# Kernel optimization log

Measured on AMD Instinct MI355X. Metric: run time of the kernel, lower is better.

Reference implementation:

```python
import jax, jax.numpy as jnp
from jax import lax
import numpy as np


D_MODEL = 2048
BATCH = 4
SEQ = 2048
DEPTH = 4

GRID_W = 64
CTX_LEN = 256
F32 = jnp.float32

N_BRANCH = 4
RMS_EPS = 1e-6
CONV_DIM = 512
CONV_WIDTH = 31
LN_EPS = 1e-5
SSD_HEADS = 12
SSD_HEAD_DIM = 64
SSD_DIM = SSD_HEADS * SSD_HEAD_DIM
SSD_GROUPS = 4
SSD_STATE = 128
SSD_CONV = 5
SSD_CHUNK = 128
SSD_XBC = SSD_DIM + 2 * SSD_GROUPS * SSD_STATE
SSD_IN = SSD_DIM + SSD_XBC + 2 * SSD_HEADS
FOURIER_GROUPS = 4
FOURIER_GROUP_DIM = 128
FOURIER_DIM = FOURIER_GROUPS * FOURIER_GROUP_DIM
RWKV_HEADS = 8
RWKV_HEAD_DIM = 64
RWKV_DIM = RWKV_HEADS * RWKV_HEAD_DIM
DECAY_LORA = 64
ICL_LORA = 64
GATE_LORA = 128
GN_EPS = 64e-5
RWKV_IN = 3 * RWKV_DIM + 2 * DECAY_LORA + ICL_LORA + GATE_LORA
RWKV_OFFSETS = [RWKV_DIM, 2 * RWKV_DIM, 3 * RWKV_DIM, 3 * RWKV_DIM + DECAY_LORA, 3 * RWKV_DIM + 2 * DECAY_LORA, 3 * RWKV_DIM + 2 * DECAY_LORA + ICL_LORA]
REC_IN = SSD_IN + RWKV_IN
IN_OFFSETS = [SSD_IN, REC_IN, REC_IN + 2 * CONV_DIM, REC_IN + 2 * CONV_DIM + FOURIER_DIM]
IN_DIM = REC_IN + 2 * CONV_DIM + FOURIER_DIM + N_BRANCH * D_MODEL
D_FF = 4 * D_MODEL


def rms_norm(v, g):
    vf = v.astype(F32)
    y = vf * lax.rsqrt(jnp.mean(vf * vf, axis=-1, keepdims=True) + RMS_EPS)
    return (y * g.astype(F32)).astype(v.dtype)


def layer_norm(v, g, b, eps):
    vf = v.astype(F32)
    mu = jnp.mean(vf, axis=-1, keepdims=True)
    var = jnp.mean(jnp.square(vf - mu), axis=-1, keepdims=True)
    return ((vf - mu) * lax.rsqrt(var + eps) * g.astype(F32) + b.astype(F32)).astype(v.dtype)


def _flip(t):
    return jnp.flip(t, axis=1)


def dwconv1d(v, w, bias):
    k, ch = w.shape
    y = lax.conv_general_dilated(v, w.astype(v.dtype)[:, None, :], (1,), [((k - 1) // 2, k // 2)],
                                 dimension_numbers=('NWC', 'WIO', 'NWC'), feature_group_count=ch)
    return y + bias.astype(v.dtype)


def token_shift(v):
    z = jnp.zeros_like(v[:, :1])
    prev = jnp.concatenate([z, v[:, :-1]], axis=1)
    nxt = jnp.concatenate([v[:, 1:], z], axis=1)
    return 0.5 * (prev + nxt) - v


def to_cols(t, rows):
    b, l, ch = t.shape
    return t.reshape(b, rows, GRID_W, ch).transpose(0, 2, 1, 3).reshape(b, l, ch)


def to_rows(t, rows):
    b, l, ch = t.shape
    return t.reshape(b, GRID_W, rows, ch).transpose(0, 2, 1, 3).reshape(b, l, ch)


def segsum(a):
    t = a.shape[-1]
    cs = jnp.cumsum(a, axis=-1)
    diff = cs[..., :, None] - cs[..., None, :]
    return jnp.where(jnp.tril(jnp.ones((t, t), dtype=bool)), diff, -jnp.inf)


def ssd_scan(xs, dt, A, Bm, Cm, h0, need_y):
    b, l, nh, p = xs.shape
    g, n = Bm.shape[2], Bm.shape[3]
    r = nh // g
    c, q = l // SSD_CHUNK, SSD_CHUNK
    xd = (xs * dt[..., None]).reshape(b, c, q, g, r, p)
    a = (dt * A).reshape(b, c, q, g, r)
    a_cs = jnp.cumsum(a, axis=2)
    Bc = Bm.reshape(b, c, q, g, n)
    decay_s = jnp.exp(a_cs[:, :, -1:] - a_cs)
    states = jnp.einsum('bcsgn,bcsgrp->bcgrpn', Bc, xd * decay_s[..., None])
    states = jnp.concatenate([h0.reshape(b, 1, g, r, p, n), states], axis=1)
    chunk_tot = jnp.pad(a_cs[:, :, -1], ((0, 0), (1, 0), (0, 0), (0, 0))).transpose(0, 2, 3, 1)
    decay_c = jnp.exp(segsum(chunk_tot))
    states = jnp.einsum('bgrzc,bcgrpn->bzgrpn', decay_c, states)
    final = states[:, -1].reshape(b, nh, p, n)
    if not need_y:
        return None, final
    Cc = Cm.reshape(b, c, q, g, n)
    L = jnp.exp(segsum(a.transpose(0, 3, 4, 1, 2)))
    CB = jnp.einsum('bclgn,bcsgn->bgcls', Cc, Bc)
    y_diag = jnp.einsum('bgrcls,bcsgrp->bclgrp', CB[:, :, None] * L, xd)
    y_off = jnp.einsum('bclgn,bcgrpn->bclgrp', Cc, states[:, :-1]) * jnp.exp(a_cs)[..., None]
    return (y_diag + y_off).reshape(b, l, nh, p), final


def ssd_branch(u, uc, ctx_out, conv_w, conv_b, A_log, dt_bias, D_skip, norm_g, w_out):
    A = -jnp.exp(A_log.astype(F32))
    dtb = dt_bias.astype(F32)
    Dsk = D_skip.astype(F32)[:, None]

    def prep(v):
        b, l, _ = v.shape
        z, xbc, dt = jnp.split(v, [SSD_DIM, SSD_DIM + SSD_XBC], axis=-1)
        xbc = jax.nn.silu(dwconv1d(xbc, conv_w, conv_b)).astype(F32)
        xs, Bm, Cm = jnp.split(xbc, [SSD_DIM, SSD_DIM + SSD_GROUPS * SSD_STATE], axis=-1)
        xs = xs.reshape(b, l, SSD_HEADS, SSD_HEAD_DIM)
        Bm = Bm.reshape(b, l, SSD_GROUPS, SSD_STATE)
        Cm = Cm.reshape(b, l, SSD_GROUPS, SSD_STATE)
        dt = jax.nn.softplus(dt.astype(F32).reshape(b, l, 2, SSD_HEADS) + dtb)
        return z, xs, Bm, Cm, dt

    def run(v, h0f, h0b, need_y):
        z, xs, Bm, Cm, dt = prep(v)
        yf, sf = ssd_scan(xs, dt[:, :, 0], A[0], Bm, Cm, h0f, need_y)
        yb, sb = ssd_scan(_flip(xs), _flip(dt[:, :, 1]), A[1], _flip(Bm), _flip(Cm), h0b, need_y)
        if not need_y:
            return None, sf, sb
        y = yf + _flip(yb) + Dsk * xs
        y = y.reshape(z.shape).astype(z.dtype) * jax.nn.silu(z)
        return rms_norm(y, norm_g) @ w_out, sf, sb

    h0 = jnp.zeros((u.shape[0], SSD_HEADS, SSD_HEAD_DIM, SSD_STATE), F32)
    yc, sf, sb = run(uc, h0, h0, ctx_out)
    y, _, _ = run(u, sf, sb, True)
    return y, yc


def rwkv7_scan(r, w, k, v, kk, ka, S0, readout):
    def step(S, inp):
        r_t, w_t, k_t, v_t, kk_t, ka_t = inp
        sa = jnp.einsum('bhvk,bhk->bhv', S, -kk_t)
        S = S * w_t[:, :, None, :] + sa[..., None] * ka_t[:, :, None, :] + v_t[..., None] * k_t[:, :, None, :]
        y = jnp.einsum('bhvk,bhk->bhv', S, r_t) if readout else None
        return S, y
    seq = tuple(jnp.moveaxis(t, 1, 0) for t in (r, w, k, v, kk, ka))
    S, ys = lax.scan(step, S0, seq)
    return (jnp.moveaxis(ys, 0, 1) if readout else None), S


def rwkv_branch(u, uc, rows, ctx_out, mu, w0, w2, a0, a2, g2, k_k, k_a, r_k, ln_g, ln_b, w_out):
    def prep(v):
        b, l, _ = v.shape
        v = v + token_shift(v) * mu
        r, k, vv, wf, wb, al, gl = jnp.split(v, RWKV_OFFSETS, axis=-1)
        heads = lambda t: t.astype(F32).reshape(b, l, RWKV_HEADS, RWKV_HEAD_DIM)

        def decay(lo, d):
            wl = -jax.nn.softplus(-(w0[d] + jnp.tanh(lo) @ w2[d])) - 0.5
            return heads(jnp.exp(-jnp.exp(wl.astype(F32))))
        a = jax.nn.sigmoid(a0 + al @ a2)
        kk = heads(k * k_k)
        kk = kk * lax.rsqrt(jnp.sum(kk * kk, axis=-1, keepdims=True) + 1e-12)
        kmod = heads(k * (1 + (a - 1) * k_a))
        g = jax.nn.sigmoid(gl) @ g2
        return heads(r), decay(wf, 0), decay(wb, 1), kmod, heads(vv), kk, kk * heads(a), g

    def run(v, S0f, S0b, need_y):
        b, l, _ = v.shape
        r, wf, wb, k, vv, kk, ka, g = prep(v)
        yf, Sf = rwkv7_scan(r, wf, k, vv, kk, ka, S0f, need_y)
        yb, Sb = rwkv7_scan(*(_flip(t) for t in (r, wb, k, vv, kk, ka)), S0b, need_y)
        if not need_y:
            return None, Sf, Sb
        y = yf + _flip(yb)
        m = jnp.mean(y, axis=-1, keepdims=True)
        var = jnp.mean(jnp.square(y - m), axis=-1, keepdims=True)
        y = ((y - m) * lax.rsqrt(var + GN_EPS)).reshape(b, l, RWKV_DIM) * ln_g + ln_b
        bonus = (jnp.sum(r * k * r_k, axis=-1, keepdims=True) * vv).reshape(b, l, RWKV_DIM)
        return ((y + bonus) * g).astype(v.dtype), Sf, Sb

    S0 = jnp.zeros((u.shape[0], RWKV_HEADS, RWKV_HEAD_DIM, RWKV_HEAD_DIM), F32)
    oc, Sf, Sb = run(uc, S0, S0, ctx_out)
    o, _, _ = run(to_cols(u, rows), Sf, Sb, True)
    y = to_rows(o, rows) @ w_out
    yc = oc @ w_out if ctx_out else None
    return y, yc


def conformer_branch(u, seg, conv_w, conv_b, ln_g, ln_b, w_out):
    b, l, _ = u.shape
    val, gate = jnp.split(u, 2, axis=-1)
    v = (val * jax.nn.sigmoid(gate)).reshape(-1, seg, CONV_DIM)
    v = dwconv1d(v, conv_w, conv_b).reshape(b, l, CONV_DIM)
    v = layer_norm(v, ln_g, ln_b, LN_EPS)
    return jax.nn.silu(v) @ w_out


def fourier_branch(u, w_out):
    b, l, _ = u.shape
    uf = u.astype(F32).reshape(b, l, FOURIER_GROUPS, FOURIER_GROUP_DIM)
    y = jnp.fft.fftn(uf, axes=(1, 3), norm='ortho').real
    return y.reshape(b, l, FOURIER_DIM).astype(u.dtype) @ w_out


def gated_merge(gate_pre, branches, w_o):
    b, l, _ = gate_pre.shape
    gates = jax.nn.sigmoid(gate_pre).reshape(b, l, N_BRANCH, D_MODEL)
    m = gates[:, :, 0] * branches[0]
    for i in range(1, N_BRANCH):
        m = m + gates[:, :, i] * branches[i]
    return m @ w_o


def hybrid_mixer(h, hc, rows, ctx_out, w_in, conv_p, ssd_p, fourier_out, rwkv_p, w_o):
    u = h @ w_in
    uc = hc @ (w_in if ctx_out else w_in[:, :REC_IN])
    u_ssd, u_rwkv, u_conv, u_fft, u_gate = jnp.split(u, IN_OFFSETS, axis=-1)
    uc_ssd, uc_rwkv = uc[..., :SSD_IN], uc[..., SSD_IN:REC_IN]
    p_ssd, pc_ssd = ssd_branch(u_ssd, uc_ssd, ctx_out, *ssd_p)
    p_rwkv, pc_rwkv = rwkv_branch(u_rwkv, uc_rwkv, rows, ctx_out, *rwkv_p)
    p_conv = conformer_branch(u_conv, GRID_W, *conv_p)
    p_fft = fourier_branch(u_fft, fourier_out)
    y = gated_merge(u_gate, (p_conv, p_ssd, p_fft, p_rwkv), w_o)
    if not ctx_out:
        return y, None
# ... rest of the reference not shown
```

## Files before the change

### kernel.hip

```cpp
#include <hip/hip_runtime.h>
#include <cstdio>
#include <cstdint>
namespace pg8 {
#define PG8_LAS __attribute__((address_space(3)))
typedef unsigned short bf16_t;
typedef short bf16x8 __attribute__((ext_vector_type(8)));
typedef float f32x4 __attribute__((ext_vector_type(4)));
typedef unsigned u32x4 __attribute__((ext_vector_type(4)));
constexpr int BM = 256, BK = 64, HALF = 128, HTB = HALF * BK * 2  , STAGE_BYTES = 8 * HTB, NXCD = 8, WGM = 8;

__host__ __device__ __forceinline__ int lds_byte(int r, int c) { const int st = (r >> 4) * 2 + (c >> 5), rr = r & 15, cc = c & 31, ob = rr * 64 + cc * 2; return st * 1024 + (ob ^ (((ob >> 9) & 1) << 5)); }
__host__ __device__ __forceinline__ void stage_rc(int b, int& R, int& C) { const int st = b / 1024, sb = b % 1024, swz = sb ^ (((sb >> 9) & 1) << 5); R = (st >> 1) * 16 + swz / 64; C = (st & 1) * 32 + (swz % 64) / 2; }
__host__ __device__ __forceinline__ int perm32(int rho) { const int n = rho >> 4, i = rho & 15; return 8 * (i >> 2) + 4 * n + (i & 3); }

struct Unit { int pm, pn, kind; };
struct Gemm { const bf16_t* A; const bf16_t* Bt; int M, N, K; };

struct StaticOrder {
    int nM, nN, nwg, G, c;
    __host__ __device__ void init(int M, int N, int G_, int c_) { nM = M / BM; nN = N / BM; nwg = nM * nN; G = G_; c = c_; }
    __host__ __device__ bool next(int i, Unit& u) const {
        const long L = (long)i * G + c; if (L >= nwg) return false;
        int wgid = (int)L; { const int q = nwg / NXCD, r = nwg % NXCD, xcd = wgid % NXCD, off = wgid / NXCD; wgid = (xcd < r ? xcd * (q + 1) : r * (q + 1) + (xcd - r) * q) + off; }
        const int nig = WGM * nN, gid = wgid / nig, fm = gid * WGM, gsz = (nM - fm) < WGM ? (nM - fm) : WGM;
// ... 205 lines not shown
        } else if (kind == 1) { const int b = u.pn >> 1; pitch = 2304; base = O0 + (size_t)(b * 2048 + u.pm * 256) * 2304 + 1280 + (u.pn & 1) * 256; }
        else if (kind == 2) { const int b = u.pn >> 1; pitch = 2304; base = O0 + (size_t)(8192 + b * 256) * 2304 + 1280 + (u.pn & 1) * 256; }
        else { pitch = 8192; base = O0 + (size_t)(u.pm * 256) * 8192 + u.pn * 256; }
        const int r0 = wr * 64 + fr, cl = wc * 32 + 8 * fq;
#pragma unroll
        for (int ai = 0; ai < 2; ++ai)
#pragma unroll
            for (int m = 0; m < 4; ++m) { bf16_t* rowp = base + (size_t)(r0 + ai * HALF + m * 16) * pitch + cl;
#pragma unroll
                for (int bj = 0; bj < 2; ++bj) { f32x4 v0 = acc[ai][bj][m][0], v1 = acc[ai][bj][m][1];
                    if (kind == 3) { v0 = __builtin_elementwise_max(v0, (f32x4){0.f, 0.f, 0.f, 0.f}); v1 = __builtin_elementwise_max(v1, (f32x4){0.f, 0.f, 0.f, 0.f}); v0 = v0 * v0; v1 = v1 * v1; }
                    *(u32x4*)(rowp + bj * HALF) = pack8(v0, v1); } }
    }
};
struct EpiChain {
    static constexpr bool PERM = true, AFTER_DRAIN = false, HOOK = true;
    const bf16_t* G; int ldg; bf16_t* Mo;
    __device__ __forceinline__ void khook(f32x4 (&acc)[2][2][4][2], const Unit& u, int t, int wr, int wc, int fr, int fq) const {
        if (t != 8 && t != 20 && t != 28) return;
        const int i = (t == 8) ? 0 : (t == 20 ? 1 : 2);
        int row0 = u.pm * BM + wr * 64 + fr; const int col0 = u.pn * BM + wc * 32 + 8 * fq + i * 2048;
        asm volatile("" : "+v"(row0));
#pragma unroll
        for (int ai = 0; ai < 2; ++ai)
#pragma unroll
            for (int m = 0; m < 4; ++m) { const bf16_t* gp = G + (size_t)(row0 + ai * HALF + m * 16) * ldg + col0;
#pragma unroll
                for (int bj = 0; bj < 2; ++bj) { const u32x4 g = *(const u32x4*)(gp + bj * HALF), h = *(const u32x4*)(gp + bj * HALF + 2048);
                    const unsigned gw[4] = {g.x, g.y, g.z, g.w}, hw[4] = {h.x, h.y, h.z, h.w};
#pragma unroll
                    for (int e2 = 0; e2 < 4; ++e2) { const float r0 = fmaxf(bflo(gw[e2]), 1e-6f) * __builtin_amdgcn_rcpf(fmaxf(bflo(hw[e2]), 1e-6f)), r1 = fmaxf(bfhi(gw[e2]), 1e-6f) * __builtin_amdgcn_rcpf(fmaxf(bfhi(hw[e2]), 1e-6f));
                        acc[ai][bj][m][e2 >> 1][(e2 & 1) * 2] *= r0; acc[ai][bj][m][e2 >> 1][(e2 & 1) * 2 + 1] *= r1; } }
                asm volatile("" ::: "memory"); }
    }
    __device__ __forceinline__ void operator()(const f32x4 (&acc)[2][2][4][2], const Unit& u, int wr, int wc, int fr, int fq) const {
        const int row0 = u.pm * BM + wr * 64 + fr, col0 = u.pn * BM + wc * 32 + 8 * fq;
#pragma unroll
        for (int ai = 0; ai < 2; ++ai)
#pragma unroll
            for (int m = 0; m < 4; ++m) { const size_t row = (size_t)(row0 + ai * HALF + m * 16);
#pragma unroll
                for (int bj = 0; bj < 2; ++bj) { const int col = col0 + bj * HALF;
                    const u32x4 g = *(const u32x4*)(G + row * ldg + col + 3 * 2048);
                    const f32x4 v0 = acc[ai][bj][m][0] * (f32x4){fmaxf(bflo(g.x), 1e-6f), fmaxf(bfhi(g.x), 1e-6f), fmaxf(bflo(g.y), 1e-6f), fmaxf(bfhi(g.y), 1e-6f)};
                    const f32x4 v1 = acc[ai][bj][m][1] * (f32x4){fmaxf(bflo(g.z), 1e-6f), fmaxf(bfhi(g.z), 1e-6f), fmaxf(bflo(g.w), 1e-6f), fmaxf(bfhi(g.w), 1e-6f)};
                    *(u32x4*)(Mo + row * 2048 + col) = pack8(v0, v1); } }
    }
};
struct EpiF32 {
    static constexpr bool PERM = true, AFTER_DRAIN = false, HOOK = false;
    bf16_t* C; float* YC;
    __device__ __forceinline__ void operator()(const f32x4 (&acc)[2][2][4][2], const Unit& u, int wr, int wc, int fr, int fq) const {
        const int row0 = u.pm * BM + wr * 64 + fr, col0 = u.pn * BM + wc * 32 + 8 * fq;
        if (u.kind == 0) {
#pragma unroll
            for (int ai = 0; ai < 2; ++ai)
#pragma unroll
                for (int m = 0; m < 4; ++m) { bf16_t* rowp = C + (size_t)(row0 + ai * HALF + m * 16) * 2048 + col0;
#pragma unroll
                    for (int bj = 0; bj < 2; ++bj) *(u32x4*)(rowp + bj * HALF) = pack8(acc[ai][bj][m][0], acc[ai][bj][m][1]); }
        } else {
            float* base = YC + (size_t)(u.kind - 1) * 1024 * 2048 + (size_t)(row0 - 8192) * 2048 + col0;
#pragma unroll
            for (int ai = 0; ai < 2; ++ai)
#pragma unroll
                for (int m = 0; m < 4; ++m) { float* rowp = base + (size_t)(ai * HALF + m * 16) * 2048;
#pragma unroll
                    for (int bj = 0; bj < 2; ++bj) { *(f32x4*)(rowp + bj * HALF) = acc[ai][bj][m][0]; *(f32x4*)(rowp + bj * HALF + 4) = acc[ai][bj][m][1]; } }
        }
// ... 42 lines not shown
constexpr size_t OFF_XBC = 1004 * MiB;
constexpr size_t OFF_DTA = 1036 * MiB;
constexpr size_t OFF_YSSD = 1038 * MiB;
constexpr size_t OFF_RW = 1092 * MiB, RW_ARR = 18 * MiB;
constexpr size_t OFF_RCH = OFF_RW;
constexpr size_t OFF_RSC = 1254 * MiB;
constexpr size_t OFF_YRW = 1255 * MiB;
constexpr size_t OFF_MBUF = 1291 * MiB;
constexpr size_t OFF_M = 1363 * MiB;
constexpr size_t OFF_Y = 1399 * MiB;
constexpr size_t OFF_WLT = 1471 * MiB;
constexpr size_t OFF_YC = 1473 * MiB;
constexpr size_t WS_END = 1537 * MiB;
constexpr int CW_Q = 8192;
constexpr int CW_BAR = 4096;
constexpr int RING_BYTES = 131072, MISC_OFF = RING_BYTES + 320, LDS_BYTES = 147456;

__device__ __forceinline__ float bf2f(unsigned short b) { return __uint_as_float((unsigned)b << 16); }
__device__ __forceinline__ float bflo(unsigned u) { return __uint_as_float(u << 16); }
__device__ __forceinline__ float bfhi(unsigned u) { return __uint_as_float(u & 0xffff0000u); }
__device__ __forceinline__ unsigned f2bf(float f) { unsigned u = __builtin_bit_cast(unsigned, f); return (u + 0x7fffu + ((u >> 16) & 1u)) >> 16; }
typedef __bf16 bf16x2_t __attribute__((ext_vector_type(2)));
__device__ __forceinline__ unsigned pk2(float lo, float hi) { const bf16x2_t r = __builtin_convertvector((f32x2){lo, hi}, bf16x2_t); return __builtin_bit_cast(unsigned, r); }
__device__ __forceinline__ float sigmoidf_(float x) { return 1.f / (1.f + __expf(-x)); }
__device__ __forceinline__ float siluf_(float x) { return x / (1.f + __expf(-x)); }
__device__ __forceinline__ float softplusf_(float x) { return fmaxf(x, 0.f) + log1pf(__expf(-fabsf(x))); }
template <int CTRL> __device__ __forceinline__ float dpp_add(float x) { return x + __int_as_float(__builtin_amdgcn_update_dpp(0, __float_as_int(x), CTRL, 0xf, 0xf, true)); }
__device__ __forceinline__ float sum8(float x) { x = dpp_add<0xB1>(x); x = dpp_add<0x4E>(x); x = dpp_add<0x141>(x); return x; }
__device__ __forceinline__ float row16_sum(float x) { x = sum8(x); x = dpp_add<0x140>(x); return x; }
__device__ __forceinline__ float wave_sum(float v) {
    const float r = row16_sum(v);
    return (__int_as_float(__builtin_amdgcn_readlane(__float_as_int(r), 0)) + __int_as_float(__builtin_amdgcn_readlane(__float_as_int(r), 16))) +
           (__int_as_float(__builtin_amdgcn_readlane(__float_as_int(r), 32)) + __int_as_float(__builtin_amdgcn_readlane(__float_as_int(r), 48)));
}
#define LDS_WAIT() asm volatile("s_waitcnt lgkmcnt(0)" ::: "memory")

struct Args { const float* in[N_IN]; float* out; unsigned char* ws; int ph_lo, ph_hi; };
typedef const __attribute__((address_space(4))) Args* KArgs;
__device__ __forceinline__ KArgs kargs() { KArgs p = (KArgs)__builtin_amdgcn_kernarg_segment_ptr(); asm volatile("" : "+s"(p)); return p; }
#define PH_IDS unsigned z_ = 0u; asm volatile("" : "+v"(z_)); const int lane_ = (int)__builtin_amdgcn_mbcnt_hi(~0u, __builtin_amdgcn_mbcnt_lo(~0u, z_)); int wv_ = wave0; asm volatile("" : "+s"(wv_)); const int lane = lane_, wave = wv_, tid = wv_ * 64 + lane_; (void)lane; (void)wave; (void)tid;

__device__ __forceinline__ int inmap(int n) {
    if (n < 2560) return n;
    if (n < 4096) return S_RKV + (n - 2560);
    if (n < 4608) { const int m = n - 4096; if (m < 24) return S_DT + m; if (m < 64) return -1; if (m < 384) return S_WF + (m - 64); return -1; }
    if (n < 5632) return S_CONV + (n - 4608);
    return S_GATE + (n - 5632);
}
__device__ __forceinline__ int rwkv_tok(int b, int j) { if (j < LCTX) return TLAT + b * LCTX + j; const int s = j - LCTX; return b * LSEQ + (s & 31) * 64 + (s >> 5); }
// ... 99 lines not shown
              if (j < 64) v = a->in[I_RW2][((size_t)(l * 2 + 0) * 64 + j) * 512 + c]; else if (j < 128) v = a->in[I_RW2][((size_t)(l * 2 + 1) * 64 + (j - 64)) * 512 + c];
              else if (j < 192) v = a->in[I_RA2][((size_t)l * 64 + (j - 128)) * 512 + c]; else v = a->in[I_RG2][((size_t)l * 128 + (j - 192)) * 512 + c];
              WLT[i] = (bf16)f2bf(v); } }
        for (int i = gt; i < 2048 * 512; i += NGT) { const int lp = i >> 9, k8 = (i & 511) * 8; unsigned o[4];
#pragma unroll
            for (int e = 0; e < 4; ++e) { float v[2];
#pragma unroll
                for (int q = 0; q < 2; ++q) { const int k = k8 + 2 * e + q; const int m = (lp * (k & 2047)) & 2047; float sn, cs; sincospif((float)m * (1.f / 1024.f), &sn, &cs); v[q] = (k < 2048 ? cs : -sn) * (1.f / 512.f); }
                o[e] = pk2(v[0], v[1]); }
            *(v4u*)(FL + (size_t)lp * 4096 + k8) = (v4u){o[0], o[1], o[2], o[3]}; }
        for (int i = gt; i < 256 * 64; i += NGT) { const int lp = i >> 6, k8 = (i & 63) * 8; unsigned o[4];
#pragma unroll
            for (int e = 0; e < 4; ++e) { float v[2];
#pragma unroll
                for (int q = 0; q < 2; ++q) { const int k = k8 + 2 * e + q; const int m = (lp * (k & 255)) & 255; float sn, cs; sincospif((float)m * (1.f / 128.f), &sn, &cs); v[q] = (k < 256 ? cs : -sn) * 0.005524271728f; }
                o[e] = pk2(v[0], v[1]); }
            *(v4u*)(FC + (size_t)lp * 512 + k8) = (v4u){o[0], o[1], o[2], o[3]}; }
        f32x4* X4 = (f32x4*)(ws + OFF_X); const f32x4* x4 = (const f32x4*)a->in[I_X]; const f32x4* c4 = (const f32x4*)a->in[I_CTX];
        for (int i = gt; i < TT * (DM / 4); i += NGT) X4[i] = (i < TLAT * (DM / 4)) ? x4[i] : c4[i - TLAT * (DM / 4)];
    }
}

__device__ __forceinline__ void norm_phase(KArgs a, int mode, const float* gY, const float* gH, const float* modY  , const float* modH  ,
                                           int bid, int G, const int wave0, int nrows, bool split = false  ) {
    PH_IDS
    unsigned char* ws = a->ws; const int gw = bid * NWAVES + wave, NGW = G * NWAVES;
    float* X = (float*)(ws + OFF_X); const bf16* Y = (const bf16*)(ws + OFF_Y); bf16* H = (bf16*)(ws + OFF_H);
    for (int row = gw; row < nrows; row += NGW) {
        const int mr = row < TLAT ? (row >> 11) : 4;
        f32x4 x[8];
        const f32x4* xr = (const f32x4*)(X + (size_t)row * DM) + lane;
#pragma unroll
        for (int j = 0; j < 8; ++j) x[j] = xr[64 * j];
        if (mode != 0) {
            const v2u* yr = (const v2u*)(Y + (size_t)row * DM) + lane; f32x4 y[8]; float ss = 0.f;
            if (split && row >= TLAT) { const f32x4* yc = (const f32x4*)((const float*)(ws + OFF_YC) + (size_t)(row - TLAT) * DM) + lane;
#pragma unroll
                for (int j = 0; j < 8; ++j) { f32x4 t = yc[64 * j];
#pragma unroll
                    for (int sl = 1; sl < 8; ++sl) t += yc[(size_t)sl * 1024 * 512 + 64 * j];
                    y[j] = t; } }
            else {
#pragma unroll
                for (int j = 0; j < 8; ++j) { const v2u t = yr[64 * j]; y[j] = (f32x4){bflo(t.x), bfhi(t.x), bflo(t.y), bfhi(t.y)}; } }
#pragma unroll
            for (int j = 0; j < 8; ++j) { ss += (y[j].x * y[j].x + y[j].y * y[j].y) + (y[j].z * y[j].z + y[j].w * y[j].w); }
            const float r = rsqrtf(wave_sum(ss) * (1.f / DM) + 1e-6f);
            const f32x4* gp = (const f32x4*)gY + lane; const f32x4* gt = (const f32x4*)(modY + (size_t)mr * 12288) + lane;
#pragma unroll
            for (int j = 0; j < 8; ++j) x[j] += gt[64 * j] * (y[j] * r * gp[64 * j]);
            if (mode == 1) { f32x4* xw = (f32x4*)(X + (size_t)row * DM) + lane;
#pragma unroll
                for (int j = 0; j < 8; ++j) xw[64 * j] = x[j]; }
            else { f32x4* ow = (f32x4*)(a->out + (size_t)row * DM) + lane;
#pragma unroll
                for (int j = 0; j < 8; ++j) ow[64 * j] = x[j]; }
        }
        if (mode != 2) {
            float ss = 0.f;
#pragma unroll
            for (int j = 0; j < 8; ++j) ss += (x[j].x * x[j].x + x[j].y * x[j].y) + (x[j].z * x[j].z + x[j].w * x[j].w);
            const float r = rsqrtf(wave_sum(ss) * (1.f / DM) + 1e-6f);
            const f32x4* gp = (const f32x4*)gH + lane; const f32x4* sh = (const f32x4*)(modH + (size_t)mr * 12288) + lane; const f32x4* sc = sh + 512;
            v2u* hw = (v2u*)(H + (size_t)row * DM) + lane;
#pragma unroll
            for (int j = 0; j < 8; ++j) { const f32x4 h = (x[j] * r * gp[64 * j]) * (sc[64 * j] + 1.f) + sh[64 * j]; hw[64 * j] = (v2u){pk2(h.x, h.y), pk2(h.z, h.w)}; }
        }
    }
}
#define XB_TMO      128
#define XB_XCNT(j)  (256  + 64 * (j))
#define XB_XSUB(j)  (1280 + 64 * (j))
#define XB_XGEN(j)  (2304 + 64 * (j))
#define XB_TOP      3328
// ... 149 lines not shown
    for (int d = 0; d < 2; ++d) {
        const int cidx = d ? (isctx ? (240 - j0) / 16 : (2544 - j0) / 16) : j0 / 16;
        unsigned char* img = ws + OFF_RCH + ((size_t)((b * 2 + d) * 8 + h) * 144 + cidx) * RCH_BYTES;
        const int laneD = d ? ((3 - fq) * 16 + fr) : lane;
#pragma unroll
        for (int nt = 0; nt < 4; ++nt) {
            float gam[4], gpv[4], G, E;
            if (d == 0) { gam[0] = Wd[0][0][nt]; gam[1] = gam[0] * Wd[0][1][nt]; gam[2] = gam[1] * Wd[0][2][nt]; gam[3] = gam[2] * Wd[0][3][nt]; G = gam[3];
                const float g1 = __int_as_float(__builtin_amdgcn_ds_bpermute((lane - 16) << 2, __float_as_int(G))), g2 = __int_as_float(__builtin_amdgcn_ds_bpermute((lane - 32) << 2, __float_as_int(G))), g3 = __int_as_float(__builtin_amdgcn_ds_bpermute((lane - 48) << 2, __float_as_int(G)));
                E = (fq >= 1 ? g1 : 1.f) * (fq >= 2 ? g2 : 1.f) * (fq >= 3 ? g3 : 1.f);
                gpv[0] = E; gpv[1] = E * gam[0]; gpv[2] = E * gam[1]; gpv[3] = E * gam[2];
#pragma unroll
                for (int i = 0; i < 4; ++i) gam[i] *= E; }
            else { gam[3] = Wd[1][3][nt]; gam[2] = gam[3] * Wd[1][2][nt]; gam[1] = gam[2] * Wd[1][1][nt]; gam[0] = gam[1] * Wd[1][0][nt]; G = gam[0];
                const float g1 = __int_as_float(__builtin_amdgcn_ds_bpermute((lane + 16) << 2, __float_as_int(G))), g2 = __int_as_float(__builtin_amdgcn_ds_bpermute((lane + 32) << 2, __float_as_int(G))), g3 = __int_as_float(__builtin_amdgcn_ds_bpermute((lane + 48) << 2, __float_as_int(G)));
                E = (fq <= 2 ? g1 : 1.f) * (fq <= 1 ? g2 : 1.f) * (fq <= 0 ? g3 : 1.f);
                gpv[3] = E; gpv[2] = E * gam[3]; gpv[1] = E * gam[2]; gpv[0] = E * gam[1];
#pragma unroll
                for (int i = 0; i < 4; ++i) gam[i] *= E; }
            float tot = G * __int_as_float(__builtin_amdgcn_ds_bpermute((lane ^ 16) << 2, __float_as_int(G)));
            tot = tot * __int_as_float(__builtin_amdgcn_ds_bpermute((lane ^ 32) << 2, __float_as_int(tot)));
            float ap[4], kp[4];
#pragma unroll
            for (int i = 0; i < 4; ++i) { const int td = d ? 15 - (4 * fq + i) : 4 * fq + i; const float ig = 1.f / gam[i];
                const float at_ = Ka[i][nt] * ig, kt_ = Km[i][nt] * ig; ap[i] = at_ * tot; kp[i] = kt_ * tot;
                NTl[td * 68 + 16 * nt + fr] = (bf16)f2bf(gpv[i] * Nn[i][nt]); RTl[td * 68 + 16 * nt + fr] = (bf16)f2bf(gam[i] * Rr[i][nt]);
                ATl[td * 68 + 16 * nt + fr] = (bf16)f2bf(at_); KTl[td * 68 + 16 * nt + fr] = (bf16)f2bf(kt_); }
            v2u pa, pk, pv;
            if (d == 0) { pa = (v2u){pk2(ap[0], ap[1]), pk2(ap[2], ap[3])}; pk = (v2u){pk2(kp[0], kp[1]), pk2(kp[2], kp[3])}; pv = (v2u){pk2(Vv[0][nt], Vv[1][nt]), pk2(Vv[2][nt], Vv[3][nt])}; }
            else { pa = (v2u){pk2(ap[3], ap[2]), pk2(ap[1], ap[0])}; pk = (v2u){pk2(kp[3], kp[2]), pk2(kp[1], kp[0])}; pv = (v2u){pk2(Vv[3][nt], Vv[2][nt]), pk2(Vv[1][nt], Vv[0][nt])}; }
            *(v2u*)(img + RCH_APT + nt * 512 + laneD * 8) = pa; *(v2u*)(img + RCH_KPT + nt * 512 + laneD * 8) = pk; *(v2u*)(img + RCH_VM + nt * 512 + laneD * 8) = pv;
            if (fq == 0) *(float*)(img + RCH_GC + (16 * nt + fr) * 4) = tot;
        }
        LDS_WAIT();
#pragma unroll
        for (int kt = 0; kt < 4; ++kt) { *(v2u*)(img + RCH_NT + kt * 512 + lane * 8) = *(const LAS v2u*)(NTl + fr * 68 + 16 * kt + 4 * fq); *(v2u*)(img + RCH_RT + kt * 512 + lane * 8) = *(const LAS v2u*)(RTl + fr * 68 + 16 * kt + 4 * fq); }
        f32x4 cAs = (f32x4){0.f, 0.f, 0.f, 0.f}, cKs = cAs, cAr = cAs, cKr = cAs;
#pragma unroll
        for (int sk = 0; sk < 4; ++sk) { const bf16x4 aA = *(const LAS bf16x4*)(ATl + fr * 68 + 16 * sk + 4 * fq), aK = *(const LAS bf16x4*)(KTl + fr * 68 + 16 * sk + 4 * fq);
            const bf16x4 bN = *(const LAS bf16x4*)(NTl + fr * 68 + 16 * sk + 4 * fq), bR = *(const LAS bf16x4*)(RTl + fr * 68 + 16 * sk + 4 * fq);
            cAs = __builtin_amdgcn_mfma_f32_16x16x16bf16_1k(aA, bN, cAs, 0, 0, 0); cKs = __builtin_amdgcn_mfma_f32_16x16x16bf16_1k(aK, bN, cKs, 0, 0, 0);
            cAr = __builtin_amdgcn_mfma_f32_16x16x16bf16_1k(aA, bR, cAr, 0, 0, 0); cKr = __builtin_amdgcn_mfma_f32_16x16x16bf16_1k(aK, bR, cKr, 0, 0, 0); }
#pragma unroll
        for (int j = 0; j < 4; ++j) { const int ii = 4 * fq + j; if (!(ii < fr)) { cAs[j] = 0.f; cKs[j] = 0.f; } if (!(ii <= fr)) { cAr[j] = 0.f; cKr[j] = 0.f; } }
        *(v2u*)(img + RCH_KST + lane * 8) = (v2u){pk2(cKs[0], cKs[1]), pk2(cKs[2], cKs[3])}; *(v2u*)(img + RCH_ART + lane * 8) = (v2u){pk2(cAr[0], cAr[1]), pk2(cAr[2], cAr[3])};
        *(v2u*)(img + RCH_KRT + lane * 8) = (v2u){pk2(cKr[0], cKr[1]), pk2(cKr[2], cKr[3])};
        *(LAS f32x4*)(ASl + (d * 16 + fr) * 20 + 4 * fq) = cAs;
        LDS_WAIT();
    }
    if (lane < 32) { const int d = lane >> 4, irow = lane & 15; float Tc[16];
// ... 207 lines not shown
    v4u pc0, pc1, pb0, pb1, px; float pdt = 0.f, pa = 0.f;
    auto issue = [&](int ch) {
        const int tok = ssd_tok(b, dir, ch * 64 + ss); const bf16* row = XBC + (size_t)tok * 1792;
        pc0 = *(const v4u*)(row + 1280 + g * 128 + sc * 8); pc1 = *(const v4u*)(row + 1280 + g * 128 + (sc + 8) * 8);
        pb0 = *(const v4u*)(row + 768 + g * 128 + sc * 8); pb1 = *(const v4u*)(row + 768 + g * 128 + (sc + 8) * 8);
        px = *(const v4u*)(row + h * 64 + sc * 8);
        if (tid < 64) { pdt = DTA[(size_t)tok * 48 + q]; pa = DTA[(size_t)tok * 48 + 24 + q]; }
    };
    issue(0);
    for (int ch = 0; ch < RJ / 64; ++ch) {
        *(LAS v4u*)(Cm + ss * 136 + sc * 8) = pc0; *(LAS v4u*)(Cm + ss * 136 + (sc + 8) * 8) = pc1;
        *(LAS v4u*)(Bm + ss * 136 + sc * 8) = pb0; *(LAS v4u*)(Bm + ss * 136 + (sc + 8) * 8) = pb1;
#pragma unroll
        for (int i = 0; i < 8; ++i) XT[(sc * 8 + i) * 72 + ss] = bfraw(px, i);
        if (tid < 64) { float x = pa;
            x += __int_as_float(__builtin_amdgcn_update_dpp(0, __float_as_int(x), 0x111, 0xf, 0xf, false)); x += __int_as_float(__builtin_amdgcn_update_dpp(0, __float_as_int(x), 0x112, 0xf, 0xf, false));
            x += __int_as_float(__builtin_amdgcn_update_dpp(0, __float_as_int(x), 0x114, 0xf, 0xf, false)); x += __int_as_float(__builtin_amdgcn_update_dpp(0, __float_as_int(x), 0x118, 0xf, 0xf, false));
            x += __int_as_float(__builtin_amdgcn_update_dpp(0, __float_as_int(x), 0x142, 0xa, 0xf, false)); x += __int_as_float(__builtin_amdgcn_update_dpp(0, __float_as_int(x), 0x143, 0xc, 0xf, false));
            CS[tid] = x; DTV[tid] = pdt; }
        __syncthreads();
        const float cl = CS[63];
        { const float scl = DTV[ss] * __expf(cl - CS[ss]);
#pragma unroll
            for (int i = 0; i < 8; ++i) { BsT[(sc * 8 + i) * 72 + ss] = (bf16)f2bf(bfe(pb0, i) * scl); BsT[((sc + 8) * 8 + i) * 72 + ss] = (bf16)f2bf(bfe(pb1, i) * scl); } }
        if (ch + 1 < RJ / 64) issue(ch + 1);
#pragma unroll
        for (int j = 0; j < 2; ++j) { const int tc = wh * 2 + j; f32x4 acc = (f32x4){0.f, 0.f, 0.f, 0.f};
            if (tc <= tl) {
#pragma unroll
                for (int ks = 0; ks < 4; ++ks) { const bf16x8 af = *(const LAS bf16x8*)(Cm + (16 * tl + fr) * 136 + ks * 32 + fq * 8), bf = *(const LAS bf16x8*)(Bm + (16 * tc + fr) * 136 + ks * 32 + fq * 8);
                    acc = __builtin_amdgcn_mfma_f32_16x16x32_bf16(af, bf, acc, 0, 0, 0); } }
            const int s = 16 * tc + fr; const float css = CS[s], dts = DTV[s];
#pragma unroll
            for (int i = 0; i < 4; ++i) { const int l = 16 * tl + 4 * fq + i; const float v = (s <= l) ? acc[i] * __expf(CS[l] - css) * dts : 0.f; Mx[l * 72 + s] = (bf16)f2bf(v); } }
        __syncthreads();
#pragma unroll
        for (int j = 0; j < 2; ++j) { const int tp = wh * 2 + j; f32x4 acc = (f32x4){0.f, 0.f, 0.f, 0.f};
#pragma unroll
            for (int ks = 0; ks < 4; ++ks) { const bf16x8 af = *(const LAS bf16x8*)(Cm + (16 * tl + fr) * 136 + ks * 32 + fq * 8), bf = *(const LAS bf16x8*)(Hb + (16 * tp + fr) * 136 + ks * 32 + fq * 8);
                acc = __builtin_amdgcn_mfma_f32_16x16x32_bf16(af, bf, acc, 0, 0, 0); }
#pragma unroll
            for (int i = 0; i < 4; ++i) acc[i] *= __expf(CS[16 * tl + 4 * fq + i]);
#pragma unroll
            for (int ks = 0; ks < 2; ++ks) { const bf16x8 af = *(const LAS bf16x8*)(Mx + (16 * tl + fr) * 72 + ks * 32 + fq * 8), bf = *(const LAS bf16x8*)(XT + (16 * tp + fr) * 72 + ks * 32 + fq * 8);
                acc = __builtin_amdgcn_mfma_f32_16x16x32_bf16(af, bf, acc, 0, 0, 0); }
#pragma unroll
            for (int i = 0; i < 4; ++i) { const int tok = ssd_tok(b, dir, ch * 64 + 16 * tl + 4 * fq + i); Yo[(size_t)tok * 768 + h * 64 + 16 * tp + fr] = acc[i]; } }
        { const float ecl = __expf(cl);
#pragma unroll
            for (int j = 0; j < 4; ++j) { const int tn = wh * 4 + j; hacc[j] = hacc[j] * ecl;
#pragma unroll
                for (int ks = 0; ks < 2; ++ks) { const bf16x8 af = *(const LAS bf16x8*)(XT + (16 * tl + fr) * 72 + ks * 32 + fq * 8), bf = *(const LAS bf16x8*)(BsT + (16 * tn + fr) * 72 + ks * 32 + fq * 8);
                    hacc[j] = __builtin_amdgcn_mfma_f32_16x16x32_bf16(af, bf, hacc[j], 0, 0, 0); } } }
        __syncthreads();
#pragma unroll
        for (int j = 0; j < 4; ++j) { const int tn = wh * 4 + j;
#pragma unroll
            for (int i = 0; i < 4; ++i) Hb[(16 * tl + 4 * fq + i) * 136 + 16 * tn + fr] = (bf16)f2bf(hacc[j][i]); }
    }
}

constexpr int NPH = 2 + 10 * DEPTH;
#ifndef PROBE_MASK
#define PROBE_MASK 0
#endif
#ifndef PROBE_P0
#define PROBE_P0 0
#endif
#ifndef PROBE_SUB
#define PROBE_SUB 0
#endif
#ifndef PROBE_REPS
#define PROBE_REPS 3
#endif
#define REPS(k) (((PROBE_MASK >> (k)) & 1) ? PROBE_REPS : 1)
constexpr int GATE_LATE = 30;
constexpr int GATE_X = 576, GATE_Z = 304;
#ifndef MK_ONE_LAUNCH
#define MK_ONE_LAUNCH 1
#endif

// ... 87 lines not shown
        for (int rep = 0; rep < REPS(3); ++rep) {
        if (IN(pb + 3)) { PH_BG post_phase(kargs(), l, bid, G, wave0); }
        if (rep + 1 < REPS(3)) xcd_barrier(bar); }
        SEAM(pb + 3);
        for (int rep = 0; rep < REPS(4); ++rep) {
        if (IN(pb + 4)) { PH_LOCALS
            __syncthreads();
            pg8::Sched2 S; S.A0 = (const char*)(ws + OFF_ACAT); S.B0 = (const char*)(wl + WO_CAT); S.A1 = S.A0; S.B1 = S.B0; S.tstep = (size_t)256 * ACW * 2; S.ntk = ACW / 64;
            S.t0.init(lastl ? TLAT / 256 : TT / 256, DM / 256); S.t1.init(0, 0); S.G = G; S.c = bid;
            pg8::EpiChain E{(const bf16*)(ws + OFF_U) + UGATE, NU, (bf16*)(ws + OFF_M)};
            pg8::gemm_phase<pg8::EpiChain, pg8::Sched2, true, true>(lds, ACW, S, E, wave0);
        }
        if (rep + 1 < REPS(4)) xcd_barrier(bar); }
        SEAM(pb + 4);
        for (int rep = 0; rep < REPS(5); ++rep) {
        if (IN(pb + 5)) { PH_LOCALS
            __syncthreads();
            pg8::SchedSplit S; S.A = (const char*)(ws + OFF_M); S.B = (const char*)(wl + WO_O); S.tstep = (size_t)256 * DM * 2; S.ntk = DM / 64; S.tm.init(32, 8); S.nctx = lastl ? 0 : 256; S.G = G; S.c = bid;
            pg8::EpiF32 E{(bf16*)(ws + OFF_Y), (float*)(ws + OFF_YC)};
            pg8::gemm_phase<pg8::EpiF32, pg8::SchedSplit, true, true>(lds, DM, S, E, wave0);
        }
        if (rep + 1 < REPS(5)) xcd_barrier(bar); }
        SEAM(pb + 5);
        if (IN(pb + 6)) { PH_LOCALS norm_phase(a, 1, ng + 1 * DM, ng + 2 * DM, mv + 2 * DM, mv + 3 * DM, bid, G, wave0, lastl ? TLAT : TT, !lastl); }
        SEAM(pb + 6);
        for (int rep = 0; rep < REPS(7); ++rep) {
        if (IN(pb + 7)) { PH_LOCALS
            __syncthreads();
            pg8::Sched2 S; S.A0 = (const char*)Hb; S.B0 = (const char*)(wl + WO_UP); S.A1 = S.A0; S.B1 = S.B0; S.tstep = (size_t)256 * DM * 2; S.ntk = DM / 64;
            S.t0.init(lastl ? TLAT / 256 : TT / 256, DFF / 256); S.t1.init(0, 0); S.G = G; S.c = bid;
            pg8::EpiBf E{3, (bf16*)(ws + OFF_HB), nullptr};
            pg8::gemm_phase<pg8::EpiBf, pg8::Sched2, true, true>(lds, DM, S, E, wave0);
        }
        if (rep + 1 < REPS(7)) xcd_barrier(bar); }
        SEAM(pb + 7);
        for (int rep = 0; rep < REPS(8); ++rep) {
        if (IN(pb + 8)) { PH_LOCALS
            __syncthreads();
            pg8::SchedSplit S; S.A = (const char*)(ws + OFF_HB); S.B = (const char*)(wl + WO_DN); S.tstep = (size_t)256 * DFF * 2; S.ntk = DFF / 64; S.tm.init(32, 8); S.nctx = lastl ? 0 : 256; S.G = G; S.c = bid;
            pg8::EpiF32 E{(bf16*)(ws + OFF_Y), (float*)(ws + OFF_YC)};
            pg8::gemm_phase<pg8::EpiF32, pg8::SchedSplit, true, true>(lds, DFF, S, E, wave0);
        }
        if (rep + 1 < REPS(8)) xcd_barrier(bar); }
        SEAM(pb + 8);
        if (IN(pb + 9)) { PH_LOCALS
            if (!lastl) norm_phase(a, 1, ng + 3 * DM, ng + 4 * DM  , mv + 5 * DM, mv + 5 * 12288  , bid, G, wave0, TT, true);
            else norm_phase(a, 2, ng + 3 * DM, nullptr, mv + 5 * DM, nullptr, bid, G, wave0, TLAT);
        }
        SEAM(pb + 9);
    }
#undef IN
#undef SEAM
}

extern "C" void kernel_launch(void* const* d_in, const int* in_sizes, int n_in, void* d_out, int out_size, void* d_ws, size_t ws_size, hipStream_t stream) {
    static int grid = 0;
    if (grid == 0) {
        if (n_in != N_IN || out_size != TLAT * DM || ws_size < WS_END) { fprintf(stderr, "kernel_launch: unexpected shapes (n_in %d out %d ws %zu); nothing launched\n", n_in, out_size, ws_size); grid = -1; return; }
        int dev = 0, cus = 0;
        if (hipGetDevice(&dev) != hipSuccess || hipDeviceGetAttribute(&cus, hipDeviceAttributeMultiprocessorCount, dev) != hipSuccess) { grid = -1; return; }
        if (hipFuncSetAttribute((const void*)fwd, hipFuncAttributeMaxDynamicSharedMemorySize, LDS_BYTES) != hipSuccess) { fprintf(stderr, "kernel_launch: hipFuncSetAttribute failed\n"); grid = -1; return; }
        int per_cu = 0;
        if (hipOccupancyMaxActiveBlocksPerMultiprocessor(&per_cu, (const void*)fwd, NTHR, LDS_BYTES) != hipSuccess || per_cu < 1) fprintf(stderr, "kernel_launch: occupancy query says %d\n", per_cu);
        (void)hipGetLastError();
        grid = cus;
        if (grid < 232) { fprintf(stderr, "kernel_launch: %d CUs: this kernel's scan phase needs > 160 workgroups\n", grid); grid = -1; return; }
    }
    if (grid < 0) return;
    if (hipMemsetAsync((char*)d_ws + OFF_CTL, 0, CTL_BYTES, stream) != hipSuccess) return;
    Args a{};
    for (int i = 0; i < N_IN; ++i) a.in[i] = (const float*)d_in[i];
    a.out = (float*)d_out; a.ws = (unsigned char*)d_ws;
#if MK_ONE_LAUNCH
    a.ph_lo = 0; a.ph_hi = NPH;
    hipLaunchKernelGGL(fwd, dim3(grid), dim3(NTHR), LDS_BYTES, stream, a);
#else
    for (int p = 0; p < NPH; ++p) { a.ph_lo = p; a.ph_hi = p + 1; hipLaunchKernelGGL(fwd, dim3(grid), dim3(NTHR), LDS_BYTES, stream, a); }
#endif
}
```

Before: 7.616 ms.

## Batch gate loads in chain epilogue, use fast intrinsics, add norm-phase repetition harness

The chain-GEMM hook and epilogue now issue all gate loads for a half-tile before any math, so memory latency overlaps. Sigmoid, silu and softplus switch to approximate reciprocal and fast log intrinsics, and bf16 stores use a hardware packed convert instead of manual rounding. The norm phase gains a REPS repetition loop with a dry mode that writes to scratch beyond the workspace end, and the required workspace size grows. The fast intrinsics slightly change numerics, and the repetition mode looks like a timing experiment.

```diff
diff --git a/kernel.hip b/kernel.hip
--- a/kernel.hip
+++ b/kernel.hip
@@ -251,29 +251,42 @@
         int row0 = u.pm * BM + wr * 64 + fr; const int col0 = u.pn * BM + wc * 32 + 8 * fq + i * 2048;
         asm volatile("" : "+v"(row0));
 #pragma unroll
-        for (int ai = 0; ai < 2; ++ai)
+        for (int ai = 0; ai < 2; ++ai) {
+            u32x4 gv[4][2], hv[4][2];
 #pragma unroll
             for (int m = 0; m < 4; ++m) { const bf16_t* gp = G + (size_t)(row0 + ai * HALF + m * 16) * ldg + col0;
 #pragma unroll
-                for (int bj = 0; bj < 2; ++bj) { const u32x4 g = *(const u32x4*)(gp + bj * HALF), h = *(const u32x4*)(gp + bj * HALF + 2048);
+                for (int bj = 0; bj < 2; ++bj) { gv[m][bj] = *(const u32x4*)(gp + bj * HALF); hv[m][bj] = *(const u32x4*)(gp + bj * HALF + 2048); } }
+            asm volatile("" ::: "memory");
+#pragma unroll
+            for (int m = 0; m < 4; ++m)
+#pragma unroll
+                for (int bj = 0; bj < 2; ++bj) { const u32x4 g = gv[m][bj], h = hv[m][bj];
                     const unsigned gw[4] = {g.x, g.y, g.z, g.w}, hw[4] = {h.x, h.y, h.z, h.w};
 #pragma unroll
                     for (int e2 = 0; e2 < 4; ++e2) { const float r0 = fmaxf(bflo(gw[e2]), 1e-6f) * __builtin_amdgcn_rcpf(fmaxf(bflo(hw[e2]), 1e-6f)), r1 = fmaxf(bfhi(gw[e2]), 1e-6f) * __builtin_amdgcn_rcpf(fmaxf(bfhi(hw[e2]), 1e-6f));
                         acc[ai][bj][m][e2 >> 1][(e2 & 1) * 2] *= r0; acc[ai][bj][m][e2 >> 1][(e2 & 1) * 2 + 1] *= r1; } }
-                asm volatile("" ::: "memory"); }
+            asm volatile("" ::: "memory");
+        }
     }
     __device__ __forceinline__ void operator()(const f32x4 (&acc)[2][2][4][2], const Unit& u, int wr, int wc, int fr, int fq) const {
         const int row0 = u.pm * BM + wr * 64 + fr, col0 = u.pn * BM + wc * 32 + 8 * fq;
 #pragma unroll
-        for (int ai = 0; ai < 2; ++ai)
+        for (int ai = 0; ai < 2; ++ai) {
+            u32x4 gv[4][2];
+#pragma unroll
+            for (int m = 0; m < 4; ++m)
+#pragma unroll
+                for (int bj = 0; bj < 2; ++bj) gv[m][bj] = *(const u32x4*)(G + (size_t)(row0 + ai * HALF + m * 16) * ldg + col0 + bj * HALF + 3 * 2048);
+            asm volatile("" ::: "memory");
 #pragma unroll
             for (int m = 0; m < 4; ++m) { const size_t row = (size_t)(row0 + ai * HALF + m * 16);
 #pragma unroll
-                for (int bj = 0; bj < 2; ++bj) { const int col = col0 + bj * HALF;
-                    const u32x4 g = *(const u32x4*)(G + row * ldg + col + 3 * 2048);
+                for (int bj = 0; bj < 2; ++bj) { const int col = col0 + bj * HALF; const u32x4 g = gv[m][bj];
                     const f32x4 v0 = acc[ai][bj][m][0] * (f32x4){fmaxf(bflo(g.x), 1e-6f), fmaxf(bfhi(g.x), 1e-6f), fmaxf(bflo(g.y), 1e-6f), fmaxf(bfhi(g.y), 1e-6f)};
                     const f32x4 v1 = acc[ai][bj][m][1] * (f32x4){fmaxf(bflo(g.z), 1e-6f), fmaxf(bfhi(g.z), 1e-6f), fmaxf(bflo(g.w), 1e-6f), fmaxf(bfhi(g.w), 1e-6f)};
                     *(u32x4*)(Mo + row * 2048 + col) = pack8(v0, v1); } }
+        }
     }
 };
 struct EpiF32 {
@@ -362,9 +375,10 @@
 __device__ __forceinline__ unsigned f2bf(float f) { unsigned u = __builtin_bit_cast(unsigned, f); return (u + 0x7fffu + ((u >> 16) & 1u)) >> 16; }
 typedef __bf16 bf16x2_t __attribute__((ext_vector_type(2)));
 __device__ __forceinline__ unsigned pk2(float lo, float hi) { const bf16x2_t r = __builtin_convertvector((f32x2){lo, hi}, bf16x2_t); return __builtin_bit_cast(unsigned, r); }
-__device__ __forceinline__ float sigmoidf_(float x) { return 1.f / (1.f + __expf(-x)); }
-__device__ __forceinline__ float siluf_(float x) { return x / (1.f + __expf(-x)); }
-__device__ __forceinline__ float softplusf_(float x) { return fmaxf(x, 0.f) + log1pf(__expf(-fabsf(x))); }
+__device__ __forceinline__ float sigmoidf_(float x) { return __builtin_amdgcn_rcpf(1.f + __expf(-x)); }
+__device__ __forceinline__ float siluf_(float x) { return x * __builtin_amdgcn_rcpf(1.f + __expf(-x)); }
+__device__ __forceinline__ float softplusf_(float x) { return fmaxf(x, 0.f) + __logf(1.f + __expf(-fabsf(x))); }
+__device__ __forceinline__ bf16 bf1(float x) { return (bf16)(pk2(x, x) & 0xffffu); }
 template <int CTRL> __device__ __forceinline__ float dpp_add(float x) { return x + __int_as_float(__builtin_amdgcn_update_dpp(0, __float_as_int(x), CTRL, 0xf, 0xf, true)); }
 __device__ __forceinline__ float sum8(float x) { x = dpp_add<0xB1>(x); x = dpp_add<0x4E>(x); x = dpp_add<0x141>(x); return x; }
 __device__ __forceinline__ float row16_sum(float x) { x = sum8(x); x = dpp_add<0x140>(x); return x; }
@@ -510,10 +524,10 @@
 }
 
 __device__ __forceinline__ void norm_phase(KArgs a, int mode, const float* gY, const float* gH, const float* modY  , const float* modH  ,
-                                           int bid, int G, const int wave0, int nrows, bool split = false  ) {
+                                           int bid, int G, const int wave0, int nrows, bool split = false  , bool dry = false  ) {
     PH_IDS
     unsigned char* ws = a->ws; const int gw = bid * NWAVES + wave, NGW = G * NWAVES;
-    float* X = (float*)(ws + OFF_X); const bf16* Y = (const bf16*)(ws + OFF_Y); bf16* H = (bf16*)(ws + OFF_H);
+    const float* X = (const float*)(ws + OFF_X); const bf16* Y = (const bf16*)(ws + OFF_Y); bf16* H = (bf16*)(ws + (dry ? WS_END + 80 * MiB : OFF_H)); float* Xw = (float*)(ws + (dry ? WS_END : OFF_X));
     for (int row = gw; row < nrows; row += NGW) {
         const int mr = row < TLAT ? (row >> 11) : 4;
         f32x4 x[8];
@@ -537,7 +551,7 @@
             const f32x4* gp = (const f32x4*)gY + lane; const f32x4* gt = (const f32x4*)(modY + (size_t)mr * 12288) + lane;
 #pragma unroll
             for (int j = 0; j < 8; ++j) x[j] += gt[64 * j] * (y[j] * r * gp[64 * j]);
-            if (mode == 1) { f32x4* xw = (f32x4*)(X + (size_t)row * DM) + lane;
+            if (mode == 1) { f32x4* xw = (f32x4*)(Xw + (size_t)row * DM) + lane;
 #pragma unroll
                 for (int j = 0; j < 8; ++j) xw[64 * j] = x[j]; }
             else { f32x4* ow = (f32x4*)(a->out + (size_t)row * DM) + lane;
@@ -733,10 +747,10 @@
             tot = tot * __int_as_float(__builtin_amdgcn_ds_bpermute((lane ^ 32) << 2, __float_as_int(tot)));
             float ap[4], kp[4];
 #pragma unroll
-            for (int i = 0; i < 4; ++i) { const int td = d ? 15 - (4 * fq + i) : 4 * fq + i; const float ig = 1.f / gam[i];
+            for (int i = 0; i < 4; ++i) { const int td = d ? 15 - (4 * fq + i) : 4 * fq + i; const float ig = __builtin_amdgcn_rcpf(gam[i]);
                 const float at_ = Ka[i][nt] * ig, kt_ = Km[i][nt] * ig; ap[i] = at_ * tot; kp[i] = kt_ * tot;
-                NTl[td * 68 + 16 * nt + fr] = (bf16)f2bf(gpv[i] * Nn[i][nt]); RTl[td * 68 + 16 * nt + fr] = (bf16)f2bf(gam[i] * Rr[i][nt]);
-                ATl[td * 68 + 16 * nt + fr] = (bf16)f2bf(at_); KTl[td * 68 + 16 * nt + fr] = (bf16)f2bf(kt_); }
+                NTl[td * 68 + 16 * nt + fr] = bf1(gpv[i] * Nn[i][nt]); RTl[td * 68 + 16 * nt + fr] = bf1(gam[i] * Rr[i][nt]);
+                ATl[td * 68 + 16 * nt + fr] = bf1(at_); KTl[td * 68 + 16 * nt + fr] = bf1(kt_); }
             v2u pa, pk, pv;
             if (d == 0) { pa = (v2u){pk2(ap[0], ap[1]), pk2(ap[2], ap[3])}; pk = (v2u){pk2(kp[0], kp[1]), pk2(kp[2], kp[3])}; pv = (v2u){pk2(Vv[0][nt], Vv[1][nt]), pk2(Vv[2][nt], Vv[3][nt])}; }
             else { pa = (v2u){pk2(ap[3], ap[2]), pk2(ap[1], ap[0])}; pk = (v2u){pk2(kp[3], kp[2]), pk2(kp[1], kp[0])}; pv = (v2u){pk2(Vv[3][nt], Vv[2][nt]), pk2(Vv[1][nt], Vv[0][nt])}; }
@@ -990,7 +1004,7 @@
         const float cl = CS[63];
         { const float scl = DTV[ss] * __expf(cl - CS[ss]);
 #pragma unroll
-            for (int i = 0; i < 8; ++i) { BsT[(sc * 8 + i) * 72 + ss] = (bf16)f2bf(bfe(pb0, i) * scl); BsT[((sc + 8) * 8 + i) * 72 + ss] = (bf16)f2bf(bfe(pb1, i) * scl); } }
+            for (int i = 0; i < 8; ++i) { BsT[(sc * 8 + i) * 72 + ss] = bf1(bfe(pb0, i) * scl); BsT[((sc + 8) * 8 + i) * 72 + ss] = bf1(bfe(pb1, i) * scl); } }
         if (ch + 1 < RJ / 64) issue(ch + 1);
 #pragma unroll
         for (int j = 0; j < 2; ++j) { const int tc = wh * 2 + j; f32x4 acc = (f32x4){0.f, 0.f, 0.f, 0.f};
@@ -1000,7 +1014,7 @@
                     acc = __builtin_amdgcn_mfma_f32_16x16x32_bf16(af, bf, acc, 0, 0, 0); } }
             const int s = 16 * tc + fr; const float css = CS[s], dts = DTV[s];
 #pragma unroll
-            for (int i = 0; i < 4; ++i) { const int l = 16 * tl + 4 * fq + i; const float v = (s <= l) ? acc[i] * __expf(CS[l] - css) * dts : 0.f; Mx[l * 72 + s] = (bf16)f2bf(v); } }
+            for (int i = 0; i < 4; ++i) { const int l = 16 * tl + 4 * fq + i; const float v = (s <= l) ? acc[i] * __expf(CS[l] - css) * dts : 0.f; Mx[l * 72 + s] = bf1(v); } }
         __syncthreads();
 #pragma unroll
         for (int j = 0; j < 2; ++j) { const int tp = wh * 2 + j; f32x4 acc = (f32x4){0.f, 0.f, 0.f, 0.f};
@@ -1024,7 +1038,7 @@
 #pragma unroll
         for (int j = 0; j < 4; ++j) { const int tn = wh * 4 + j;
 #pragma unroll
-            for (int i = 0; i < 4; ++i) Hb[(16 * tl + 4 * fq + i) * 136 + 16 * tn + fr] = (bf16)f2bf(hacc[j][i]); }
+            for (int i = 0; i < 4; ++i) Hb[(16 * tl + 4 * fq + i) * 136 + 16 * tn + fr] = bf1(hacc[j][i]); }
     }
 }
 
@@ -1158,7 +1172,9 @@
         }
         if (rep + 1 < REPS(5)) xcd_barrier(bar); }
         SEAM(pb + 5);
-        if (IN(pb + 6)) { PH_LOCALS norm_phase(a, 1, ng + 1 * DM, ng + 2 * DM, mv + 2 * DM, mv + 3 * DM, bid, G, wave0, lastl ? TLAT : TT, !lastl); }
+        for (int rep = 0; rep < REPS(6); ++rep) {
+        if (IN(pb + 6)) { PH_LOCALS norm_phase(a, 1, ng + 1 * DM, ng + 2 * DM, mv + 2 * DM, mv + 3 * DM, bid, G, wave0, lastl ? TLAT : TT, !lastl, rep > 0); }
+        if (rep + 1 < REPS(6)) xcd_barrier(bar); }
         SEAM(pb + 6);
         for (int rep = 0; rep < REPS(7); ++rep) {
         if (IN(pb + 7)) { PH_LOCALS
@@ -1192,7 +1208,7 @@
 extern "C" void kernel_launch(void* const* d_in, const int* in_sizes, int n_in, void* d_out, int out_size, void* d_ws, size_t ws_size, hipStream_t stream) {
     static int grid = 0;
     if (grid == 0) {
-        if (n_in != N_IN || out_size != TLAT * DM || ws_size < WS_END) { fprintf(stderr, "kernel_launch: unexpected shapes (n_in %d out %d ws %zu); nothing launched\n", n_in, out_size, ws_size); grid = -1; return; }
+        if (n_in != N_IN || out_size != TLAT * DM || ws_size < WS_END + 120 * MiB) { fprintf(stderr, "kernel_launch: unexpected shapes (n_in %d out %d ws %zu); nothing launched\n", n_in, out_size, ws_size); grid = -1; return; }
         int dev = 0, cus = 0;
         if (hipGetDevice(&dev) != hipSuccess || hipDeviceGetAttribute(&cus, hipDeviceAttributeMultiprocessorCount, dev) != hipSuccess) { grid = -1; return; }
         if (hipFuncSetAttribute((const void*)fwd, hipFuncAttributeMaxDynamicSharedMemorySize, LDS_BYTES) != hipSuccess) { fprintf(stderr, "kernel_launch: hipFuncSetAttribute failed\n"); grid = -1; return; }
```

New measurement: 7.375 ms. 1.03x faster.
